# Kernel tuning notes

Measured on AMD Instinct MI355X. Metric: run time of the kernel, lower is better.

The kernel has to match this reference:

```python
import numpy as np
import jax
import jax.numpy as jnp
from jax import lax


D_MODEL = 2048
BATCH = 4
SEQ = 2048
DEPTH = 1

GLA_HEADS = 4
GLA_DK = D_MODEL // 2
GLA_DV = D_MODEL
GLA_HK = GLA_DK // GLA_HEADS
GLA_HV = GLA_DV // GLA_HEADS
GLA_GATE_RANK = 16
GLA_TAU = 16.0
GLA_CHUNK = 64

NSA_HEADS = 16
NSA_KV_HEADS = 4
NSA_GROUP = NSA_HEADS // NSA_KV_HEADS
NSA_HD = D_MODEL // NSA_HEADS
CMP_STRIDE = 16
CMP_LEN = 2 * CMP_STRIDE
CMP_HIDDEN = 256
SLC_BLOCK = 64
SLC_TOPN = 16
WINDOW = 512
NSA_Q_BLOCK = 32

D_FF = ((8 * D_MODEL // 3 + 255) // 256) * 256

IN_SPLIT_SIZES = (GLA_DK, GLA_DK, GLA_DV, GLA_DV, GLA_GATE_RANK,
                  NSA_HEADS * NSA_HD, 6 * NSA_KV_HEADS * NSA_HD, 3 * NSA_HEADS,
                  2 * D_MODEL)
IN_WIDTH = sum(IN_SPLIT_SIZES)

NEG_INF = -1e30
RMS_EPS = 1e-6


def rms_norm(x, g):
    xf = x.astype(jnp.float32)
    y = xf * lax.rsqrt(jnp.mean(xf * xf, axis=-1, keepdims=True) + RMS_EPS)
    return (y * g.astype(jnp.float32)).astype(x.dtype)


def masked_softmax(s, valid):
    s = jnp.where(valid, s.astype(jnp.float32), NEG_INF)
    return jnp.where(valid, jax.nn.softmax(s, axis=-1), 0.0)


def gla_mixer(q, k, v, r, gate_lr, w_gate, b_gate, norm_g):
    B, S, _ = q.shape
    C = GLA_CHUNK
    n = S // C
    H = GLA_HEADS
    f32 = jnp.float32
    log_a = jax.nn.log_sigmoid((gate_lr @ w_gate + b_gate).astype(f32)) / GLA_TAU

    def heads(t, d):
        return t.astype(f32).reshape(B, n, C, H, d).transpose(0, 3, 1, 2, 4)

    qh = heads(q, GLA_HK) * (GLA_HK ** -0.5)
    kh = heads(k, GLA_HK)
    vh = heads(v, GLA_HV)
    b = jnp.cumsum(heads(log_a, GLA_HK), axis=3)
    b_last = b[:, :, :, -1:]
    q_dec = qh * jnp.exp(b)
    k_dec = kh * jnp.exp(-b)
    k_end = kh * jnp.exp(b_last - b)
    causal = jnp.tril(jnp.ones((C, C), dtype=bool))
    attn = jnp.where(causal, jnp.einsum('bhncd,bhnsd->bhncs', q_dec, k_dec), 0.0)
    o_intra = jnp.einsum('bhncs,bhnse->bhnce', attn, vh)

    def step(state, inp):
        q_c, k_c, v_c, decay = inp
        o = jnp.einsum('bhcd,bhde->bhce', q_c, state)
        state = decay[..., None] * state + jnp.einsum('bhcd,bhce->bhde', k_c, v_c)
        return state, o

    xs = (jnp.moveaxis(q_dec, 2, 0), jnp.moveaxis(k_end, 2, 0), jnp.moveaxis(vh, 2, 0),
          jnp.moveaxis(jnp.exp(b_last[:, :, :, 0]), 2, 0))
    state0 = jnp.zeros((B, H, GLA_HK, GLA_HV), f32)
    _, o_inter = lax.scan(step, state0, xs)
    o = o_intra + jnp.moveaxis(o_inter, 0, 2)
    o = o.transpose(0, 2, 3, 1, 4).reshape(B, S, H, GLA_HV)
    o = rms_norm(o, norm_g) * jax.nn.silu(r.astype(f32).reshape(B, S, H, GLA_HV))
    return o.reshape(B, S, GLA_DV).astype(q.dtype)


def compress_blocks(t, pe, w1, w2):
    b, hk, s, hd = t.shape
    chunks = t.reshape(b, hk, s // CMP_STRIDE, CMP_STRIDE, hd)
    blocks = jnp.concatenate([chunks[:, :, :-1], chunks[:, :, 1:]], axis=3) + pe
    flat = blocks.reshape(b, hk, blocks.shape[2], CMP_LEN * hd)
    return jax.nn.silu(flat @ w1) @ w2


def cmp_to_slc_weights(n_cmp, n_slc):
    c0 = np.arange(n_cmp)[:, None] * CMP_STRIDE
    s0 = np.arange(n_slc)[None, :] * SLC_BLOCK
    ov = np.clip(np.minimum(c0 + CMP_LEN, s0 + SLC_BLOCK) - np.maximum(c0, s0), 0, None)
    return jnp.asarray(ov / CMP_LEN, dtype=jnp.float32)


def nsa_mixer(q, kv, gate_logits, pe_k, w_ck1, w_ck2, pe_v, w_cv1, w_cv2):
    B, S, _ = q.shape
    Hk, G, hd, Q = NSA_KV_HEADS, NSA_GROUP, NSA_HD, NSA_Q_BLOCK
    qh = q.reshape(B, S, Hk, G, hd).transpose(0, 2, 3, 1, 4) * (hd ** -0.5)
    kvh = kv.reshape(B, S, 6, Hk, hd).transpose(2, 0, 3, 1, 4)
    k_c_raw, v_c_raw, k_s, v_s, k_w, v_w = (kvh[i] for i in range(6))
    k_cmp = compress_blocks(k_c_raw, pe_k, w_ck1, w_ck2)
    v_cmp = compress_blocks(v_c_raw, pe_v, w_cv1, w_cv2)
    n_cmp = k_cmp.shape[2]
    n_slc = S // SLC_BLOCK
    top_n = min(SLC_TOPN, n_slc)
    m_cs = cmp_to_slc_weights(n_cmp, n_slc)
    cmp_end = jnp.arange(n_cmp) * CMP_STRIDE + CMP_LEN - 1
    blk = jnp.arange(n_slc)
    k_sb = k_s.reshape(B, Hk, n_slc, SLC_BLOCK, hd)
    v_sb = v_s.reshape(B, Hk, n_slc, SLC_BLOCK, hd)
    pad = ((0, 0), (0, 0), (WINDOW, 0), (0, 0))
    k_wp = jnp.pad(k_w, pad)
    v_wp = jnp.pad(v_w, pad)
    gates = jax.nn.sigmoid(gate_logits.astype(jnp.float32)).reshape(B, S, 3, Hk, G).transpose(2, 0, 3, 4, 1)
    gather = jax.vmap(jax.vmap(lambda blocks, idx: blocks[idx]))

    def block(i):
        start = i * Q
        t = start + jnp.arange(Q)
        qb = lax.dynamic_slice_in_dim(qh, start, Q, axis=3)
        s_c = jnp.einsum('bhgqd,bhcd->bhgqc', qb, k_cmp)
        p_c = masked_softmax(s_c, cmp_end[None, :] <= t[:, None])
        o_c = jnp.einsum('bhgqc,bhcd->bhgqd', p_c, v_cmp)
        imp = jnp.einsum('bhgqc,cn->bhqn', p_c, m_cs)
        cur = t[:, None] // SLC_BLOCK
        forced = (blk[None, :] == 0) | (blk[None, :] == cur) | (blk[None, :] == cur - 1)
        imp = jnp.where(forced, jnp.inf, imp)
        imp = jnp.where(blk[None, :] * SLC_BLOCK <= t[:, None], imp, -jnp.inf)
        _, idx = lax.top_k(imp, top_n)
        k_sel = gather(k_sb, idx)
        v_sel = gather(v_sb, idx)
        pos = idx[..., None] * SLC_BLOCK + jnp.arange(SLC_BLOCK)
        valid_sel = (pos <= t[:, None, None])[:, :, None].reshape(B, Hk, 1, Q, top_n * SLC_BLOCK)
        s_s = jnp.einsum('bhgqd,bhqnkd->bhgqnk', qb, k_sel).reshape(B, Hk, G, Q, top_n * SLC_BLOCK)
        p_s = masked_softmax(s_s, valid_sel)
        o_s = jnp.einsum('bhgqm,bhqmd->bhgqd', p_s, v_sel.reshape(B, Hk, Q, top_n * SLC_BLOCK, hd))
        k_win = lax.dynamic_slice_in_dim(k_wp, start, Q + WINDOW, axis=2)
        v_win = lax.dynamic_slice_in_dim(v_wp, start, Q + WINDOW, axis=2)
        kpos = start - WINDOW + jnp.arange(Q + WINDOW)
        valid_w = (kpos[None, :] <= t[:, None]) & (kpos[None, :] > t[:, None] - WINDOW) & (kpos[None, :] >= 0)
        s_w = jnp.einsum('bhgqd,bhkd->bhgqk', qb, k_win)
        p_w = masked_softmax(s_w, valid_w)
        o_w = jnp.einsum('bhgqk,bhkd->bhgqd', p_w, v_win)
        gb = lax.dynamic_slice_in_dim(gates, start, Q, axis=4)[..., None]
        return gb[0] * o_c + gb[1] * o_s + gb[2] * o_w

    out = lax.map(block, jnp.arange(S // Q))
    out = out.transpose(1, 0, 4, 2, 3, 5).reshape(B, S, NSA_HEADS * hd)
    return out.astype(q.dtype)


def setup_inputs(seed: int = 0) -> dict:
    key = jax.random.key(seed)
    ks = jax.random.split(key, 24)
    L = DEPTH
    f32 = jnp.float32

    def nrm(k, shape, fan_in):
        return jax.random.normal(k, shape, f32) * (fan_in ** -0.5)

    def gain(k, shape):
        return 1.0 + 0.02 * jax.random.normal(k, shape, f32)

    cin = CMP_LEN * NSA_HD
    return {
        'x': jax.random.normal(ks[0], (BATCH, SEQ, D_MODEL), f32),
        'g_mix': gain(ks[1], (L, D_MODEL)),
        'w_in': nrm(ks[2], (L, D_MODEL, IN_WIDTH), D_MODEL),
        'w_gla_gate': nrm(ks[3], (L, GLA_GATE_RANK, GLA_DK), GLA_GATE_RANK),
        'b_gla_gate': 0.1 * jax.random.normal(ks[4], (L, GLA_DK), f32),
        'g_gla_out': gain(ks[5], (L, GLA_HV)),
        'pe_cmp_k': 0.1 * jax.random.normal(ks[6], (L, CMP_LEN, NSA_HD), f32),
        'w_cmp_k1': nrm(ks[7], (L, cin, CMP_HIDDEN), cin),
        'w_cmp_k2': nrm(ks[8], (L, CMP_HIDDEN, NSA_HD), CMP_HIDDEN),
        'pe_cmp_v': 0.1 * jax.random.normal(ks[9], (L, CMP_LEN, NSA_HD), f32),
        'w_cmp_v1': nrm(ks[10], (L, cin, CMP_HIDDEN), cin),
        'w_cmp_v2': nrm(ks[11], (L, CMP_HIDDEN, NSA_HD), CMP_HIDDEN),
        'w_proj_gla': nrm(ks[12], (L, GLA_DV, D_MODEL), GLA_DV),
        'w_proj_nsa': nrm(ks[13], (L, NSA_HEADS * NSA_HD, D_MODEL), NSA_HEADS * NSA_HD),
        'w_out': nrm(ks[14], (L, D_MODEL, D_MODEL), D_MODEL),
        'g_ffn': gain(ks[15], (L, D_MODEL)),
        'w_ffn_gate': nrm(ks[16], (L, D_MODEL, D_FF), D_MODEL),
        'w_ffn_up': nrm(ks[17], (L, D_MODEL, D_FF), D_MODEL),
        'w_ffn_down': nrm(ks[18], (L, D_FF, D_MODEL), D_FF),
        'g_final': gain(ks[19], (D_MODEL,)),
    }


def reference(x, g_mix, w_in, w_gla_gate, b_gla_gate, g_gla_out, pe_cmp_k, w_cmp_k1, w_cmp_k2,
              pe_cmp_v, w_cmp_v1, w_cmp_v2, w_proj_gla, w_proj_nsa, w_out, g_ffn,
              w_ffn_gate, w_ffn_up, w_ffn_down, g_final):
    split_points = [int(v) for v in np.cumsum(IN_SPLIT_SIZES)[:-1]]
    for l in range(DEPTH):
        h = rms_norm(x, g_mix[l])
        z = h @ w_in[l]
        gq, gk, gv, gr, glr, nq, nkv, ngate, mgate = jnp.split(z, split_points, axis=-1)
        o_gla = gla_mixer(gq, gk, gv, gr, glr, w_gla_gate[l], b_gla_gate[l], g_gla_out[l])
        o_nsa = nsa_mixer(nq, nkv, ngate, pe_cmp_k[l], w_cmp_k1[l], w_cmp_k2[l],
                          pe_cmp_v[l], w_cmp_v1[l], w_cmp_v2[l])
        gate_a, gate_b = jnp.split(jax.nn.sigmoid(mgate), 2, axis=-1)
        merged = gate_a * (o_gla @ w_proj_gla[l]) + gate_b * (o_nsa @ w_proj_nsa[l])
        x = x + merged @ w_out[l]
        h = rms_norm(x, g_ffn[l])
        x = x + (jax.nn.silu(h @ w_ffn_gate[l]) * (h @ w_ffn_up[l])) @ w_ffn_down[l]
    return rms_norm(x, g_final)
```

## Files before the change

kernel.hip:

```cpp
#include <hip/hip_runtime.h>
#include <hip/hip_cooperative_groups.h>
#include <cstdio>
#include <cstdint>
namespace cg = cooperative_groups;
#define MK_N_LAUNCHES 1
#define REPEAT_MASK 0
namespace pg8 {
#define PG8_LAS __attribute__((address_space(3)))
typedef unsigned short bf16_t;
typedef short bf16x8 __attribute__((ext_vector_type(8)));
typedef float f32x4 __attribute__((ext_vector_type(4)));
typedef unsigned u32x4 __attribute__((ext_vector_type(4)));
constexpr int BM = 256, BK = 64, HALF = 128, HTB = HALF * BK * 2  , STAGE_BYTES = 8 * HTB, NXCD = 8, WGM = 8;

__host__ __device__ __forceinline__ int lds_byte(int r, int c) { const int st = (r >> 4) * 2 + (c >> 5), rr = r & 15, cc = c & 31, ob = rr * 64 + cc * 2; return st * 1024 + (ob ^ (((ob >> 9) & 1) << 5)); }
__host__ __device__ __forceinline__ void stage_rc(int b, int& R, int& C) { const int st = b / 1024, sb = b % 1024, swz = sb ^ (((sb >> 9) & 1) << 5); R = (st >> 1) * 16 + swz / 64; C = (st & 1) * 32 + (swz % 64) / 2; }
__host__ __device__ __forceinline__ int perm32(int rho) { const int n = rho >> 4, i = rho & 15; return 8 * (i >> 2) + 4 * n + (i & 3); }

struct Unit { int pm, pn; };
struct Gemm { const bf16_t* A; const bf16_t* Bt; int M, N, K; };

struct StaticOrder {
    int nM, nN, nwg, G, c;
    __host__ __device__ void init(int M, int N, int G_, int c_) { nM = M / BM; nN = N / BM; nwg = nM * nN; G = G_; c = c_; }
// ... 420 lines not shown
        for (int s = 0; s < 8; ++s) acc = MFMA32(fa[0][s], fb[0][s], acc);
        const int t2 = (tk + 2 < 32) ? tk + 2 : 0;
#pragma unroll
        for (int s = 0; s < 8; ++s) { fa[0][s] = *(const bf16x8*)(ap + (size_t)t2 * ZW + 16 * s); fb[0][s] = *(const bf16x8*)(bp + t2 * 128 + 16 * s); }
#pragma unroll
        for (int s = 0; s < 8; ++s) acc = MFMA32(fa[1][s], fb[1][s], acc);
    }
    { const float bs = bias1[which * 256 + 32 * w + r];
#pragma unroll
      for (int i = 0; i < 16; ++i) { const int row = (i & 3) + 8 * (i >> 2) + 4 * hh; const float v = acc[i] + bs; hid[row * 264 + 32 * w + r] = (bf16)f2bf(v * sigm(v)); } }
    __syncthreads();
    if (w < 4) {
        f32x16 o; for (int i = 0; i < 16; ++i) o[i] = 0.f;
        const bf16* b2 = W2T + ((size_t)which * 128 + 32 * w + r) * 256 + 8 * hh;
#pragma unroll
        for (int s = 0; s < 16; ++s) { const bf16x8 a = *(const LAS bf16x8*)(hid + r * 264 + 16 * s + 8 * hh); const bf16x8 bb = *(const bf16x8*)(b2 + 16 * s); o = MFMA32(a, bb, o); }
        const int d = 32 * w + r;
        if (which == 0) {
#pragma unroll
            for (int i = 0; i < 16; ++i) { const int cc = 32 * j + (i & 3) + 8 * (i >> 2) + 4 * hh; KC[(((size_t)b * 4 + hk) * 128 + cc) * 128 + d] = (bf16)f2bf(o[i]); }
        } else {
#pragma unroll
            for (int a4 = 0; a4 < 4; ++a4) { v2u wv; wv.x = pk2(o[4 * a4], o[4 * a4 + 1]); wv.y = pk2(o[4 * a4 + 2], o[4 * a4 + 3]);
                *(v2u*)(VCT + (((size_t)b * 4 + hk) * 128 + d) * 128 + 32 * j + 8 * a4 + 4 * hh) = wv; }
        }
    }
    __syncthreads();
}
DI void vt_item(Frame& F, int item) {
    const bf16* Z = (const bf16*)(F.ws + WS_Z);
    const int dhalf = item & 1, tile = (item >> 1) & 31, hk = (item >> 6) & 3, b = (item >> 8) & 3, which = item >> 10;
    bf16* VT = (bf16*)(F.ws + (which ? WS_VTW : WS_VTS));
    LAS bf16* scr = (LAS bf16*)(F.lds + F.wave * 8448);
    const int lane = F.lane;
    const bf16* src = Z + ((size_t)b * SEQ + tile * 64) * ZW + ZNKV + (3 + 2 * which) * 512 + hk * 128 + dhalf * 64;
#pragma unroll
    for (int p = 0; p < 8; ++p) { const int tok = 8 * p + (lane >> 3), d8 = (lane & 7) * 8; const v4u v = *(const v4u*)(src + (size_t)tok * ZW + d8);
        LAS unsigned* dst = (LAS unsigned*)(scr + tok * 66 + d8); dst[0] = v.x; dst[1] = v.y; dst[2] = v.z; dst[3] = v.w; }
    LDS_WAIT();
#pragma unroll
    for (int p = 0; p < 8; ++p) { const int d = 8 * p + (lane >> 3), t8 = (lane & 7) * 8; unsigned short e[8];
#pragma unroll
        for (int q = 0; q < 8; ++q) e[q] = scr[(t8 + q) * 66 + d];
        v4u o; o.x = e[0] | ((unsigned)e[1] << 16); o.y = e[2] | ((unsigned)e[3] << 16); o.z = e[4] | ((unsigned)e[5] << 16); o.w = e[6] | ((unsigned)e[7] << 16);
        *(v4u*)(VT + (((size_t)b * 4 + hk) * 128 + dhalf * 64 + d) * SEQ + tile * 64 + t8) = o; }
    LDS_WAIT();
}
DI void p2_prep(Frame& F) {
    const int gw = F.bid * 8 + F.wave;
    if (F.G == 256) {
        if (F.bid < 128) { n1_item(F, F.bid); __syncthreads(); for (int it = gw; it < 2048; it += 1024) vt_item(F, it); }
        else { for (int k = 0; k < 4; ++k) g1_item(F, (F.bid - 128) * 4 + k); }
    } else {
        for (int it = F.bid; it < 128 + 512; it += F.G) { if (it < 128) n1_item(F, it); else g1_item(F, it - 128); }
        __syncthreads();
        for (int it = gw; it < 2048; it += F.G * 8) vt_item(F, it);
    }
}

template <int NT>
DI void g2_item(Frame& F, int item) {
    constexpr int DV = 32 * NT, NJ = 16 / NT, ST_BYTES = DV * 264 * 2;
    const bf16* Z = (const bf16*)(F.ws + WS_Z);
    const bf16* QD = (const bf16*)(F.ws + WS_QD); const bf16* KET = (const bf16*)(F.ws + WS_KET); const bf16* ATT = (const bf16*)(F.ws + WS_ATT); const float* DECAY = (const float*)(F.ws + WS_DECAY);
    float* O = F.out;
    const int bh = item / NJ, js = item % NJ, b = bh >> 2, h = bh & 3;
    LAS bf16* ST = (LAS bf16*)(F.lds);
    LAS bf16* VT = (LAS bf16*)(F.lds + ST_BYTES);
    const int tid = F.tid, w = F.wave, fr = F.lane & 15, fq = F.lane >> 4, mt = w >> 1, nt0 = (w & 1) * NT;
    for (int e = tid; e < ST_BYTES / 4; e += 512) ((LAS unsigned*)ST)[e] = 0u;
    f32x4 Sacc[2][2 * NT];
#pragma unroll
    for (int a = 0; a < 2; ++a)
#pragma unroll
        for (int c2 = 0; c2 < 2 * NT; ++c2) Sacc[a][c2] = (f32x4){0.f, 0.f, 0.f, 0.f};
    const int vtok = tid >> 3, vd4 = (tid & 7) * 4 * NT;
    const size_t vcol = ZGV + h * 512 + DV * js;
    v2u vv_n[NT]; bf16x8 aatt_n[2], aqd_n[8], aket_n[2][2]; f32x4 dec_n[2];
#define G2_LOAD(cc) do { const size_t itemc_ = (size_t)bh * 32 + (cc), t0_ = (size_t)b * SEQ + (cc) * 64; \
        _Pragma("unroll") for (int q = 0; q < NT; ++q) vv_n[q] = *(const v2u*)(Z + (t0_ + vtok) * ZW + vcol + vd4 + 4 * q); \
        _Pragma("unroll") for (int s = 0; s < 2; ++s) aatt_n[s] = *(const bf16x8*)(ATT + itemc_ * 4096 + (16 * mt + fr) * 64 + 32 * s + 8 * fq); \
        _Pragma("unroll") for (int s = 0; s < 8; ++s) aqd_n[s] = *(const bf16x8*)(QD + (t0_ + 16 * mt + fr) * 1024 + h * 256 + 32 * s + 8 * fq); \
        _Pragma("unroll") for (int mi = 0; mi < 2; ++mi) { \
            _Pragma("unroll") for (int s = 0; s < 2; ++s) aket_n[mi][s] = *(const bf16x8*)(KET + (itemc_ * 256 + 32 * w + 16 * mi + fr) * 64 + 32 * s + 8 * fq); \
            dec_n[mi] = *(const f32x4*)(DECAY + itemc_ * 256 + 32 * w + 16 * mi + 4 * fq); } } while (0)
    G2_LOAD(0);
    f32x4 o_prev[NT];
#pragma unroll
    for (int q = 0; q < NT; ++q) o_prev[q] = (f32x4){0.f, 0.f, 0.f, 0.f};
    for (int c = 0; c < 32; ++c) {
        const size_t t0 = (size_t)b * SEQ + c * 64;
        v2u vv[NT];
#pragma unroll
        for (int q = 0; q < NT; ++q) vv[q] = vv_n[q];
        bf16x8 aatt[2], aqd[8], aket[2][2]; f32x4 dec[2];
#pragma unroll
        for (int s = 0; s < 2; ++s) aatt[s] = aatt_n[s];
#pragma unroll
        for (int s = 0; s < 8; ++s) aqd[s] = aqd_n[s];
#pragma unroll
        for (int mi = 0; mi < 2; ++mi) { aket[mi][0] = aket_n[mi][0]; aket[mi][1] = aket_n[mi][1]; dec[mi] = dec_n[mi]; }
        if (c > 0) {
#pragma unroll
            for (int q = 0; q < NT; ++q)
#pragma unroll
                for (int jj = 0; jj < 4; ++jj) O[(t0 - 64 + 16 * mt + 4 * fq + jj) * 2048 + h * 512 + DV * js + 16 * (nt0 + q) + fr] = o_prev[q][jj]; }
        if (c + 1 < 32) G2_LOAD(c + 1);
#pragma unroll
        for (int q = 0; q < NT; ++q) {
            VT[(vd4 + 4 * q + 0) * 72 + vtok] = (bf16)(vv[q].x & 0xffffu); VT[(vd4 + 4 * q + 1) * 72 + vtok] = (bf16)(vv[q].x >> 16);
            VT[(vd4 + 4 * q + 2) * 72 + vtok] = (bf16)(vv[q].y & 0xffffu); VT[(vd4 + 4 * q + 3) * 72 + vtok] = (bf16)(vv[q].y >> 16); }
        BAR_LDS();
#pragma unroll
        for (int q = 0; q < NT; ++q) { const int nt = nt0 + q; f32x4 o = {0.f, 0.f, 0.f, 0.f};
#pragma unroll
            for (int s = 0; s < 2; ++s) { const bf16x8 bb = *(const LAS bf16x8*)(VT + (16 * nt + fr) * 72 + 32 * s + 8 * fq); o = MFMA16(aatt[s], bb, o); }
#pragma unroll
            for (int s = 0; s < 8; ++s) { const bf16x8 bb = *(const LAS bf16x8*)(ST + (16 * nt + fr) * 264 + 32 * s + 8 * fq); o = MFMA16(aqd[s], bb, o); }
            o_prev[q] = o; }
#pragma unroll
        for (int mi = 0; mi < 2; ++mi)
#pragma unroll
            for (int ni = 0; ni < 2 * NT; ++ni) { f32x4 a = Sacc[mi][ni] * dec[mi];
#pragma unroll
                for (int s = 0; s < 2; ++s) { const bf16x8 bb = *(const LAS bf16x8*)(VT + (16 * ni + fr) * 72 + 32 * s + 8 * fq); a = MFMA16(aket[mi][s], bb, a); }
                Sacc[mi][ni] = a; }
        BAR_LDS();
#pragma unroll
        for (int mi = 0; mi < 2; ++mi)
#pragma unroll
            for (int ni = 0; ni < 2 * NT; ++ni) { v2u wv; wv.x = pk2(Sacc[mi][ni][0], Sacc[mi][ni][1]); wv.y = pk2(Sacc[mi][ni][2], Sacc[mi][ni][3]);
                *(LAS v2u*)(ST + (16 * ni + fr) * 264 + 32 * w + 16 * mi + 4 * fq) = wv; }
    }
    { const size_t t0 = (size_t)b * SEQ + 31 * 64;
#pragma unroll
      for (int q = 0; q < NT; ++q)
#pragma unroll
          for (int jj = 0; jj < 4; ++jj) O[(t0 + 16 * mt + 4 * fq + jj) * 2048 + h * 512 + DV * js + 16 * (nt0 + q) + fr] = o_prev[q][jj]; }
    BAR_LDS();
}
#undef G2_LOAD

DI void gla_out_row(Frame& F, int rowh) {
    const bf16* Z = (const bf16*)(F.ws + WS_Z); bf16* OG = (bf16*)(F.ws + WS_BUFB);
    const int t = rowh >> 2, h = rowh & 3, lane = F.lane;
    const f32x4* op = (const f32x4*)(F.out + (size_t)t * 2048 + h * 512) + lane;
    const f32x4 a = op[0], bq = op[64];
    float s = (a.x * a.x + a.y * a.y) + (a.z * a.z + a.w * a.w) + (bq.x * bq.x + bq.y * bq.y) + (bq.z * bq.z + bq.w * bq.w);
    const float rs = rsqrtf(wave_sum(s) * (1.f / 512.f) + RMS_EPS);
#pragma unroll
    for (int q = 0; q < 2; ++q) { const f32x4 v = q ? bq : a; const f32x4 g = ((const f32x4*)F.g_gla_out)[lane + 64 * q];
        const v2u rw = *(const v2u*)(Z + (size_t)t * ZW + ZGR + h * 512 + 4 * lane + 256 * q);
        const float r0 = blo(rw.x), r1 = bhi(rw.x), r2 = blo(rw.y), r3 = bhi(rw.y);
        v2u w; w.x = pk2(v.x * rs * g.x * (r0 * sigm(r0)), v.y * rs * g.y * (r1 * sigm(r1))); w.y = pk2(v.z * rs * g.z * (r2 * sigm(r2)), v.w * rs * g.w * (r3 * sigm(r3)));
        *(v2u*)(OG + (size_t)t * 2048 + h * 512 + 4 * lane + 256 * q) = w; }
}
DI int pi_key(int r) { return (r & ~12) | ((r & 4) << 1) | ((r & 8) >> 1); }

constexpr int KB_PITCH = 272, VB_PITCH = 144, KB_BYTES = 64 * KB_PITCH, KV_BUF = KB_BYTES + 128 * VB_PITCH;
constexpr int NSA_X = 2 * KV_BUF;
constexpr int NSA_IMPR = KV_BUF  , NSA_MSK = NSA_X + 69632, NSA_END = NSA_MSK + 256;
static_assert(NSA_END <= LDS_BYTES, "NSA LDS map");
struct TileRegs { v4u k[2], v[2]; };
DI void tile_gload(TileRegs& R, const bf16* kg, size_t kpitch, const bf16* vg, size_t vpitch, int tid) {
#pragma unroll
    for (int j = 0; j < 2; ++j) { const int c = tid + 512 * j;
        R.k[j] = *(const v4u*)(kg + (size_t)(c >> 4) * kpitch + (c & 15) * 8); R.v[j] = *(const v4u*)(vg + (size_t)(c >> 3) * vpitch + (c & 7) * 8); }
}
DI void tile_sstore(const TileRegs& R, LAS unsigned char* buf, int tid) {
#pragma unroll
    for (int j = 0; j < 2; ++j) { const int c = tid + 512 * j;
        *(LAS v4u*)(buf + (c >> 4) * KB_PITCH + (c & 15) * 16) = R.k[j]; *(LAS v4u*)(buf + KB_BYTES + (c >> 3) * VB_PITCH + (c & 7) * 16) = R.v[j]; }
}
DI void qk_lds(f32x16& x0, f32x16& x1, const LAS unsigned char* kb, const bf16x8 (&qf)[8]) {
#pragma unroll
    for (int i = 0; i < 16; ++i) { x0[i] = 0.f; x1[i] = 0.f; }
#pragma unroll
    for (int s = 0; s < 8; ++s) { const bf16x8 a0 = *(const LAS bf16x8*)(kb + 32 * s); const bf16x8 a1 = *(const LAS bf16x8*)(kb + 32 * KB_PITCH + 32 * s);
        x0 = MFMA32(a0, qf[s], x0); x1 = MFMA32(a1, qf[s], x1); }
}
DI void pv_lds(f32x16 (&o)[4], const f32x16& p0, const f32x16& p1, const LAS unsigned char* vb) {
#pragma unroll
    for (int mt = 0; mt < 2; ++mt)
#pragma unroll
        for (int s2 = 0; s2 < 2; ++s2) { const f32x16& p = mt ? p1 : p0;
            const bf16x8 pf = pack8(p[8 * s2], p[8 * s2 + 1], p[8 * s2 + 2], p[8 * s2 + 3], p[8 * s2 + 4], p[8 * s2 + 5], p[8 * s2 + 6], p[8 * s2 + 7]);
#pragma unroll
            for (int dt = 0; dt < 4; ++dt) { const bf16x8 a = *(const LAS bf16x8*)(vb + (32 * dt) * VB_PITCH + (32 * mt + 16 * s2) * 2); o[dt] = MFMA32(a, pf, o[dt]); } }
}
DI void softmax_step(f32x16& x0, f32x16& x1, float& m, float& l, f32x16 (&o)[4], bool rowok, float CS) {
    float mx = fmaxf(x0[0], x1[0]);
#pragma unroll
    for (int i = 1; i < 16; ++i) mx = fmaxf(mx, fmaxf(x0[i], x1[i]));
    mx = rowok ? mx : -INFINITY;
    mx = fmaxf(mx, __shfl_xor(mx, 32));
    const float mnew = fmaxf(m, mx);
    const bool need = (mnew - m) > 62.0f;
    if (__any(need)) {
        const float m2 = need ? mnew : m; const float alpha = __builtin_amdgcn_exp2f((m - m2) * CS); m = m2; l *= alpha;
#pragma unroll
        for (int dt = 0; dt < 4; ++dt) o[dt] = o[dt] * alpha;
    }
    const float negmc = rowok ? -m * CS : -INFINITY;
    float ps0 = 0.f, ps1 = 0.f;
#pragma unroll
    for (int i = 0; i < 16; ++i) { x0[i] = __builtin_amdgcn_exp2f(__builtin_fmaf(x0[i], CS, negmc)); x1[i] = __builtin_amdgcn_exp2f(__builtin_fmaf(x1[i], CS, negmc)); ps0 += x0[i]; ps1 += x1[i]; }
    l += ps0 + ps1;
}

DI void nsa_item(Frame& F, int item) {
    const bf16* Z = (const bf16*)(F.ws + WS_Z);
    const bf16* KC = (const bf16*)(F.ws + WS_KC); const bf16* VCT = (const bf16*)(F.ws + WS_VCT); const bf16* VTS = (const bf16*)(F.ws + WS_VTS); const bf16* VTW = (const bf16*)(F.ws + WS_VTW);
    bf16* ON = (bf16*)(F.ws + WS_ON);
    const int qt = item & 31, hk = (item >> 5) & 3, b = item >> 7;
    int tid = F.tid; asm volatile("" : "+v"(tid));
    const int w = F.wave, lane = tid & 63, r = lane & 31, hh = lane >> 5, g = w >> 1, th = w & 1;
    const int head = hk * 4 + g, tl = 32 * th + r  , t = 64 * qt + tl;
    const size_t trow = (size_t)b * SEQ + t;
    LAS unsigned char* buf0 = F.lds; LAS unsigned char* buf1 = F.lds + KV_BUF;
    LAS float* part = (LAS float*)(F.lds + NSA_X);
    LAS unsigned* oacc = (LAS unsigned*)(F.lds + NSA_X);
// ... 27 lines not shown
        for (int i = 0; i < 16; ++i) o[dt][i] = 0.f;
    BAR_LDS();
    {
        const int cmax = (t - 31) >> 4;
        float mx = -1e30f, ps = 0.f;
#pragma unroll 1
        for (int T = 0; T < 2; ++T) { f32x16 x0, x1; qk_lds(x0, x1, (T ? buf1 : buf0) + kboff, qf); float mm = -1e30f;
#pragma unroll
            for (int i = 0; i < 16; ++i) { const int cb = 64 * T + 16 * (i >> 3) + 8 * hh + (i & 7);
                x0[i] = (cb <= cmax) ? x0[i] * CS : -INFINITY; x1[i] = (cb + 32 <= cmax) ? x1[i] * CS : -INFINITY; mm = fmaxf(mm, fmaxf(x0[i], x1[i])); }
            mm = fmaxf(mm, __shfl_xor(mm, 32));
            const float mnew = fmaxf(mx, mm); float s = 0.f;
#pragma unroll
            for (int i = 0; i < 16; ++i) s += exp2f(x0[i] - mnew) + exp2f(x1[i] - mnew);
            ps = ps * exp2f(mx - mnew) + s; mx = mnew; }
        ps += __shfl_xor(ps, 32);
        const float inv = ps > 0.f ? 1.0f / ps : 0.f;
        LAS float* prow = part + ((size_t)(g * 64 + tl) * 34) * 2;
        asm volatile("" : "+v"(prow));
#pragma unroll 1
        for (int T = 0; T < 2; ++T) { f32x16 x0, x1; qk_lds(x0, x1, (T ? buf1 : buf0) + kboff, qf);
#pragma unroll
            for (int i = 0; i < 16; ++i) { const int cb = 64 * T + 16 * (i >> 3) + 8 * hh + (i & 7);
                const float s0 = (cb <= cmax) ? x0[i] * CS : -INFINITY, s1 = (cb + 32 <= cmax) ? x1[i] * CS : -INFINITY; x0[i] = exp2f(s0 - mx) * inv; x1[i] = exp2f(s1 - mx) * inv; }
#pragma unroll
            for (int mt = 0; mt < 2; ++mt)
#pragma unroll
                for (int s2 = 0; s2 < 2; ++s2) { const f32x16& p = mt ? x1 : x0;
                    const int n0 = 16 * T + 8 * mt + 4 * s2 + 2 * hh;
                    const float A = (p[8 * s2] + p[8 * s2 + 1]) + (p[8 * s2 + 2] + 0.5f * p[8 * s2 + 3]);
                    const float Bv = (0.5f * p[8 * s2 + 3] + p[8 * s2 + 4]) + (p[8 * s2 + 5] + p[8 * s2 + 6]) + 0.5f * p[8 * s2 + 7];
                    const float Cv = 0.5f * p[8 * s2 + 7];
                    prow[(n0) * 2] = A; prow[(n0 + 1) * 2] = Bv; prow[(n0 + 2) * 2 + 1] = Cv; }
            pv_lds(o, x0, x1, (T ? buf1 : buf0) + vboff); }
#pragma unroll
        for (int dt = 0; dt < 4; ++dt) o[dt] = o[dt] * gate_c;
    }
    BAR_LDS();
    tile_sstore(R, buf0, tid);
#pragma unroll
    for (int k4 = 0; k4 < 4; ++k4) { const int e = tid + 512 * k4, tok = e >> 5, n = e & 31; float s = 0.f;
#pragma unroll
        for (int gg = 0; gg < 4; ++gg) { const LAS float* pp = part + ((size_t)(gg * 64 + tok) * 34 + n) * 2; s += pp[0] + pp[1]; }
        impr[tok * 33 + n] = s; }
    BAR_LDS();
    if (qt < 16) { if (tid < 64) msk[tid] = (2u << qt) - 1u; }
    else {
#pragma unroll
        for (int k4 = 0; k4 < 4; ++k4) { const int e = tid + 512 * k4, tok = e >> 5, n = e & 31;
            if (n == 0) __hip_atomic_fetch_or(&msk[tok], 1u | (1u << qt) | (1u << (qt - 1)), __ATOMIC_RELAXED, __HIP_MEMORY_SCOPE_WORKGROUP);
            else if (n <= qt - 2) { const float v = impr[tok * 33 + n]; int rank = 0;
                for (int m2 = 1; m2 <= qt - 2; ++m2) { const float u = impr[tok * 33 + m2]; rank += (u > v || (u == v && m2 < n)) ? 1 : 0; }
                if (rank < 13) __hip_atomic_fetch_or(&msk[tok], 1u << n, __ATOMIC_RELAXED, __HIP_MEMORY_SCOPE_WORKGROUP); } }
    }
    BAR_LDS();
    const unsigned mymask = msk[tl];
#pragma unroll
    for (int dt = 0; dt < 4; ++dt)
#pragma unroll
        for (int i = 0; i < 16; i += 2) oacc_l[(dt * 8 + (i >> 1)) * 64] = pk2(o[dt][i], o[dt][i + 1]);
#pragma unroll
    for (int dt = 0; dt < 4; ++dt)
#pragma unroll
        for (int i = 0; i < 16; ++i) o[dt][i] = 0.f;
    float m = -1e30f, l = 0.f;
    for (int i = 0; i < ntile; ++i) {
        if (i + 1 < ntile) { const int i1 = i + 1; const bool br = i1 >= nsel; const int n1 = br ? wlo + (i1 - nsel) : i1;
            tile_gload(R, (br ? kwin : ksel) + (size_t)(64 * n1) * ZW, ZW, (br ? vwin : vsel) + 64 * n1, SEQ, tid); }
        if (i == nsel) {
            l += __shfl_xor(l, 32);
            const float f = l > 0.f ? gate_s / l : 0.f;
#pragma unroll
            for (int dt = 0; dt < 4; ++dt)
#pragma unroll
                for (int i2 = 0; i2 < 16; i2 += 2) { LAS unsigned* ap = oacc_l + (dt * 8 + (i2 >> 1)) * 64; const unsigned pw = *ap;
                    *ap = pk2(blo(pw) + f * o[dt][i2], bhi(pw) + f * o[dt][i2 + 1]); o[dt][i2] = 0.f; o[dt][i2 + 1] = 0.f; }
            m = -1e30f; l = 0.f;
        }
        const bool win = i >= nsel; const int n = win ? wlo + (i - nsel) : i;
        LAS unsigned char* bufc = (i & 1) ? buf1 : buf0;
        f32x16 x0, x1; qk_lds(x0, x1, bufc + kboff, qf);
        const bool rowok = win ? true : (((mymask >> n) & 1u) != 0u);
        if (n == qt || (win && n == qt - 8)) {
            const int lim = t - 64 * n, lo_lim = win ? lim - 512 : -100000;
#pragma unroll
            for (int i2 = 0; i2 < 16; ++i2) { const int kk = 16 * (i2 >> 3) + 8 * hh + (i2 & 7);
                x0[i2] = (kk <= lim && kk > lo_lim) ? x0[i2] : -INFINITY; x1[i2] = (kk + 32 <= lim && kk + 32 > lo_lim) ? x1[i2] : -INFINITY; }
        }
        softmax_step(x0, x1, m, l, o, rowok, CS);
        pv_lds(o, x0, x1, bufc + vboff);
        if (i + 1 < ntile) tile_sstore(R, (i & 1) ? buf0 : buf1, tid);
        BAR_LDS();
    }
    {
        l += __shfl_xor(l, 32);
        const float f = l > 0.f ? gate_w / l : 0.f;
        bf16* op = ON + trow * 2048 + head * 128 + 4 * hh;
#pragma unroll
        for (int dt = 0; dt < 4; ++dt)
#pragma unroll
            for (int a4 = 0; a4 < 4; ++a4) { const unsigned p0 = oacc_l[(dt * 8 + 2 * a4) * 64], p1 = oacc_l[(dt * 8 + 2 * a4 + 1) * 64];
                v2u wv; wv.x = pk2(blo(p0) + f * o[dt][4 * a4], bhi(p0) + f * o[dt][4 * a4 + 1]); wv.y = pk2(blo(p1) + f * o[dt][4 * a4 + 2], bhi(p1) + f * o[dt][4 * a4 + 3]);
                *(v2u*)(op + 32 * dt + 8 * a4) = wv; }
    }
    BAR_LDS();
}
DI int queue_next(Frame& F, unsigned* ctr) {
    LAS int* slot = (LAS int*)(F.lds + LDS_BYTES - 128);
    if (F.tid == 0) *slot = (int)atomicAdd(ctr, 1u);
    BAR_LDS(); const int v = *slot; BAR_LDS();
    return v;
}
DI void p3_scan_nsa(Frame& F) {
    for (int it = F.bid; it < 128; it += F.G) g2_item<2>(F, it);
    unsigned* ctr = (unsigned*)(F.ws + WS_CTL + 8192);
#pragma unroll 1
    for (;;) { const int it = queue_next(F, ctr); if (it >= 512) break; nsa_item(F, (it & 15) * 32 + (31 - (it >> 4))); }
}
DI void p4_gla_out(Frame& F) {
    const int gw = F.bid * 8 + F.wave, NGW = F.G * 8;
    for (int rh = gw; rh < MTOK * 4; rh += NGW) gla_out_row(F, rh);
}

#define XB_TMO      128
#define XB_XCNT(j)  (256  + 64 * (j))
#define XB_XSUB(j)  (1280 + 64 * (j))
#define XB_XGEN(j)  (2304 + 64 * (j))
#define XB_TOP      3328
#define XB_TOPGEN   3392
#define XCD_BAR_WORDS 3456
#define XB_SPIN_CAP (1u << 18)

__device__ __forceinline__ unsigned xb_ld(unsigned* p)              { return __hip_atomic_load(p, __ATOMIC_RELAXED, __HIP_MEMORY_SCOPE_AGENT); }
__device__ __forceinline__ unsigned xb_add(unsigned* p, unsigned v) { return __hip_atomic_fetch_add(p, v, __ATOMIC_RELAXED, __HIP_MEMORY_SCOPE_AGENT); }
__device__ __forceinline__ unsigned xb_xcc_id() { return (unsigned)__builtin_amdgcn_s_getreg((3 << 11) | 20) & 0xFu; }
#define XB_SPIN(cond, bar) do { unsigned _sp = 0; while (cond) { __builtin_amdgcn_s_sleep(1); \
    if ((++_sp & 255u) == 0u) { if (xb_ld(&(bar)[XB_TMO])) break; if (_sp > XB_SPIN_CAP) { atomicAdd(&(bar)[XB_TMO], 1u); break; } } } } while (0)
struct XcdBarrier {
    unsigned* bar; unsigned x;
    volatile LAS unsigned* st;
};

__device__ __forceinline__ XcdBarrier xcd_barrier_post(unsigned* bar, volatile LAS unsigned* st) {
    XcdBarrier b; b.bar = bar; b.x = xb_xcc_id(); b.st = st;
    if (threadIdx.x == 0) (void)xb_add(&bar[XB_XCNT(b.x)], 1u);
    return b;
}
__device__ __forceinline__ void xcd_barrier_complete(unsigned* bar, unsigned x, unsigned& nloc, unsigned& nx) {
// ... 45 lines not shown
constexpr int N_PHASES = 11;
__global__ void __launch_bounds__(512, 2) hybrid_fwd(Args args) {
    extern __shared__ __attribute__((aligned(16))) unsigned char lds_raw[];
    Frame F;
    F.lds = (LAS unsigned char*)lds_raw;
    F.tid = threadIdx.x; F.lane = F.tid & 63; F.wave = __builtin_amdgcn_readfirstlane(F.tid >> 6); F.G = gridDim.x; F.bid = blockIdx.x;
    F.x = args.in[0]; F.g_mix = args.in[1]; F.w_in = args.in[2]; F.w_gla_gate = args.in[3]; F.b_gla_gate = args.in[4]; F.g_gla_out = args.in[5];
    F.pe_k = args.in[6]; F.w_ck1 = args.in[7]; F.w_ck2 = args.in[8]; F.pe_v = args.in[9]; F.w_cv1 = args.in[10]; F.w_cv2 = args.in[11];
    F.w_pg = args.in[12]; F.w_pn = args.in[13]; F.w_out = args.in[14]; F.g_ffn = args.in[15]; F.w_fg = args.in[16]; F.w_fu = args.in[17]; F.w_fd = args.in[18]; F.g_final = args.in[19];
    F.out = args.out; F.ws = args.ws;
    const int lo = args.ph_lo, hi = args.ph_hi;
    volatile LAS unsigned* bst = (volatile LAS unsigned*)(F.lds + LDS_BYTES - 64);
    if (F.tid < 16) bst[F.tid] = 0u;
    __syncthreads();
    XcdBarrier xbar = xcd_barrier_post((unsigned*)(F.ws + WS_CTL + 65536), bst);
    if (lo < 0) cg::this_grid().sync();
    typedef pg8::bf16_t pb;
#ifndef PH_MASK
#define PH_MASK 0x7ff
#endif
#define IN(k) (((PH_MASK >> (k)) & 1) && lo <= (k) && (k) < hi)
#ifndef REPEAT_MASK
#define REPEAT_MASK 0
#endif
#define NREP(k) (1 + ((REPEAT_MASK >> (k)) & 1))
#define SEAM(k) do { if (IN(k) && IN((k) + 1)) xcd_barrier(xbar); } while (0)
    if (IN(0)) { for (int rep = 0; rep < NREP(0); ++rep) p0_prologue(F, rep == 0); } SEAM(0);
    if (IN(1)) for (int rep = 0; rep < NREP(1); ++rep) {
        pg8::Gemm g{(const pb*)(F.ws + WS_BUFA), (const pb*)(F.ws + WS_WINT), MTOK, ZW, DM}; pg8::StaticOrder S; S.init(MTOK, ZW, F.G, F.bid);
        pg8::EpiBf16Plain E{(pb*)(F.ws + WS_Z), ZW};
        pg8::gemm_phase<pg8::EpiBf16Plain, pg8::StaticOrder, true, true>(F.lds, g, S, E);
    } SEAM(1);
    if (IN(2)) { for (int rep = 0; rep < NREP(2); ++rep) p2_prep(F); } SEAM(2);
    if (IN(3)) { p3_scan_nsa(F); } SEAM(3);
    if (IN(4)) { p4_gla_out(F); } SEAM(4);
    if (IN(5)) {
        { pg8::Gemm g{(const pb*)(F.ws + WS_BUFB), (const pb*)(F.ws + WS_WPG), MTOK, DM, DM}; pg8::StaticOrder S; S.init(MTOK, DM, F.G, F.bid);
          pg8::EpiGate<false> E{(pb*)(F.ws + WS_MERGED), (const pb*)(F.ws + WS_Z) + ZMG, DM, ZW};
          pg8::gemm_phase<pg8::EpiGate<false>, pg8::StaticOrder, true, true>(F.lds, g, S, E); }
        { pg8::Gemm g{(const pb*)(F.ws + WS_ON), (const pb*)(F.ws + WS_WPN), MTOK, DM, DM}; pg8::StaticOrder S; S.init(MTOK, DM, F.G, F.bid);
          pg8::EpiGate<true> E{(pb*)(F.ws + WS_MERGED), (const pb*)(F.ws + WS_Z) + ZMG + 2048, DM, ZW};
          pg8::gemm_phase<pg8::EpiGate<true>, pg8::StaticOrder, true, true>(F.lds, g, S, E); }
    } SEAM(5);
    if (IN(6)) {
        pg8::Gemm g{(const pb*)(F.ws + WS_MERGED), (const pb*)(F.ws + WS_WOUT), MTOK, DM, DM}; pg8::StaticOrder S; S.init(MTOK, DM, F.G, F.bid);
        pg8::EpiResF32 E{F.x, F.out, DM};
        pg8::gemm_phase<pg8::EpiResF32, pg8::StaticOrder, true, true>(F.lds, g, S, E);
    } SEAM(6);
    if (IN(7)) { for (int rep = 0; rep < NREP(7); ++rep) p7_norm_ffnw(F); } SEAM(7);
    if (IN(8)) for (int rep = 0; rep < NREP(8); ++rep) {
        pg8::Gemm g{(const pb*)(F.ws + WS_BUFB), (const pb*)(F.ws + WS_WGU), MTOK, 2 * DFF, DM}; pg8::StaticOrder S; S.init(MTOK, 2 * DFF, F.G, F.bid);
        pg8::EpiSwiGLU E{(pb*)(F.ws + WS_ACT), DFF};
        pg8::gemm_phase<pg8::EpiSwiGLU, pg8::StaticOrder, true, true>(F.lds, g, S, E);
    } SEAM(8);
    if (IN(9)) {
        pg8::Gemm g{(const pb*)(F.ws + WS_ACT), (const pb*)(F.ws + WS_WD), MTOK, DM, DFF}; pg8::StaticOrder S; S.init(MTOK, DM, F.G, F.bid);
        pg8::EpiResF32 E{F.out, F.out, DM};
        pg8::gemm_phase<pg8::EpiResF32, pg8::StaticOrder, true, true>(F.lds, g, S, E);
    } SEAM(9);
    if (IN(10)) { p10_final(F); }
#undef IN
#undef SEAM
}

extern "C" void kernel_launch(void* const* d_in, const int* in_sizes, int n_in, void* d_out, int out_size, void* d_ws, size_t ws_size, hipStream_t stream) {
    static int grid = 0;
    if (grid == 0) {
// ... 24 lines not shown
```

Measured before the change: 1.678 ms.

## Software-pipeline LDS fragment loads against MFMAs in GLA scan and NSA attention

Restructures the inner loops of the GLA chunk scan and the NSA QK/PV routines so LDS fragment reads are issued ahead into double-buffered registers, with sched_barriers separating loads from MFMA bursts. The scan now stores each chunk's output immediately instead of carrying it to the next iteration, and loads the decay just in time rather than prefetching it. It also adds opaque asm on lane/tid to stop the compiler rematerialising them, and a per-repeat queue counter for phase 3. The aim is to hide LDS latency behind matrix work, at the cost of higher register pressure and possibly less freedom for the scheduler.

```diff
diff --git a/kernel.hip b/kernel.hip
--- a/kernel.hip
+++ b/kernel.hip
@@ -476,7 +476,7 @@
     const int dhalf = item & 1, tile = (item >> 1) & 31, hk = (item >> 6) & 3, b = (item >> 8) & 3, which = item >> 10;
     bf16* VT = (bf16*)(F.ws + (which ? WS_VTW : WS_VTS));
     LAS bf16* scr = (LAS bf16*)(F.lds + F.wave * 8448);
-    const int lane = F.lane;
+    int lane = F.lane; asm volatile("" : "+v"(lane));
     const bf16* src = Z + ((size_t)b * SEQ + tile * 64) * ZW + ZNKV + (3 + 2 * which) * 512 + hk * 128 + dhalf * 64;
 #pragma unroll
     for (int p = 0; p < 8; ++p) { const int tok = 8 * p + (lane >> 3), d8 = (lane & 7) * 8; const v4u v = *(const v4u*)(src + (size_t)tok * ZW + d8);
@@ -511,7 +511,8 @@
     const int bh = item / NJ, js = item % NJ, b = bh >> 2, h = bh & 3;
     LAS bf16* ST = (LAS bf16*)(F.lds);
     LAS bf16* VT = (LAS bf16*)(F.lds + ST_BYTES);
-    const int tid = F.tid, w = F.wave, fr = F.lane & 15, fq = F.lane >> 4, mt = w >> 1, nt0 = (w & 1) * NT;
+    int tid = F.tid; asm volatile("" : "+v"(tid));
+    const int w = F.wave, fr = tid & 15, fq = (tid >> 4) & 3, mt = w >> 1, nt0 = (w & 1) * NT;
     for (int e = tid; e < ST_BYTES / 4; e += 512) ((LAS unsigned*)ST)[e] = 0u;
     f32x4 Sacc[2][2 * NT];
 #pragma unroll
@@ -520,18 +521,15 @@
         for (int c2 = 0; c2 < 2 * NT; ++c2) Sacc[a][c2] = (f32x4){0.f, 0.f, 0.f, 0.f};
     const int vtok = tid >> 3, vd4 = (tid & 7) * 4 * NT;
     const size_t vcol = ZGV + h * 512 + DV * js;
-    v2u vv_n[NT]; bf16x8 aatt_n[2], aqd_n[8], aket_n[2][2]; f32x4 dec_n[2];
+    v2u vv_n[NT]; bf16x8 aatt_n[2], aqd_n[8], aket_n[2][2];
 #define G2_LOAD(cc) do { const size_t itemc_ = (size_t)bh * 32 + (cc), t0_ = (size_t)b * SEQ + (cc) * 64; \
         _Pragma("unroll") for (int q = 0; q < NT; ++q) vv_n[q] = *(const v2u*)(Z + (t0_ + vtok) * ZW + vcol + vd4 + 4 * q); \
         _Pragma("unroll") for (int s = 0; s < 2; ++s) aatt_n[s] = *(const bf16x8*)(ATT + itemc_ * 4096 + (16 * mt + fr) * 64 + 32 * s + 8 * fq); \
         _Pragma("unroll") for (int s = 0; s < 8; ++s) aqd_n[s] = *(const bf16x8*)(QD + (t0_ + 16 * mt + fr) * 1024 + h * 256 + 32 * s + 8 * fq); \
         _Pragma("unroll") for (int mi = 0; mi < 2; ++mi) { \
             _Pragma("unroll") for (int s = 0; s < 2; ++s) aket_n[mi][s] = *(const bf16x8*)(KET + (itemc_ * 256 + 32 * w + 16 * mi + fr) * 64 + 32 * s + 8 * fq); \
-            dec_n[mi] = *(const f32x4*)(DECAY + itemc_ * 256 + 32 * w + 16 * mi + 4 * fq); } } while (0)
+            } } while (0)
     G2_LOAD(0);
-    f32x4 o_prev[NT];
-#pragma unroll
-    for (int q = 0; q < NT; ++q) o_prev[q] = (f32x4){0.f, 0.f, 0.f, 0.f};
     for (int c = 0; c < 32; ++c) {
         const size_t t0 = (size_t)b * SEQ + c * 64;
         v2u vv[NT];
@@ -543,32 +541,53 @@
 #pragma unroll
         for (int s = 0; s < 8; ++s) aqd[s] = aqd_n[s];
 #pragma unroll
-        for (int mi = 0; mi < 2; ++mi) { aket[mi][0] = aket_n[mi][0]; aket[mi][1] = aket_n[mi][1]; dec[mi] = dec_n[mi]; }
-        if (c > 0) {
-#pragma unroll
-            for (int q = 0; q < NT; ++q)
-#pragma unroll
-                for (int jj = 0; jj < 4; ++jj) O[(t0 - 64 + 16 * mt + 4 * fq + jj) * 2048 + h * 512 + DV * js + 16 * (nt0 + q) + fr] = o_prev[q][jj]; }
+        for (int mi = 0; mi < 2; ++mi) { aket[mi][0] = aket_n[mi][0]; aket[mi][1] = aket_n[mi][1];
+            dec[mi] = *(const f32x4*)(DECAY + ((size_t)bh * 32 + c) * 256 + 32 * w + 16 * mi + 4 * fq); }
         if (c + 1 < 32) G2_LOAD(c + 1);
 #pragma unroll
         for (int q = 0; q < NT; ++q) {
             VT[(vd4 + 4 * q + 0) * 72 + vtok] = (bf16)(vv[q].x & 0xffffu); VT[(vd4 + 4 * q + 1) * 72 + vtok] = (bf16)(vv[q].x >> 16);
             VT[(vd4 + 4 * q + 2) * 72 + vtok] = (bf16)(vv[q].y & 0xffffu); VT[(vd4 + 4 * q + 3) * 72 + vtok] = (bf16)(vv[q].y >> 16); }
         BAR_LDS();
-#pragma unroll
-        for (int q = 0; q < NT; ++q) { const int nt = nt0 + q; f32x4 o = {0.f, 0.f, 0.f, 0.f};
-#pragma unroll
-            for (int s = 0; s < 2; ++s) { const bf16x8 bb = *(const LAS bf16x8*)(VT + (16 * nt + fr) * 72 + 32 * s + 8 * fq); o = MFMA16(aatt[s], bb, o); }
-#pragma unroll
-            for (int s = 0; s < 8; ++s) { const bf16x8 bb = *(const LAS bf16x8*)(ST + (16 * nt + fr) * 264 + 32 * s + 8 * fq); o = MFMA16(aqd[s], bb, o); }
-            o_prev[q] = o; }
-#pragma unroll
-        for (int mi = 0; mi < 2; ++mi)
-#pragma unroll
-            for (int ni = 0; ni < 2 * NT; ++ni) { f32x4 a = Sacc[mi][ni] * dec[mi];
-#pragma unroll
-                for (int s = 0; s < 2; ++s) { const bf16x8 bb = *(const LAS bf16x8*)(VT + (16 * ni + fr) * 72 + 32 * s + 8 * fq); a = MFMA16(aket[mi][s], bb, a); }
-                Sacc[mi][ni] = a; }
+        {
+            bf16x8 bvo[NT][2], bs[8];
+#pragma unroll
+            for (int q = 0; q < NT; ++q)
+#pragma unroll
+                for (int s = 0; s < 2; ++s) bvo[q][s] = *(const LAS bf16x8*)(VT + (16 * (nt0 + q) + fr) * 72 + 32 * s + 8 * fq);
+#pragma unroll
+            for (int s = 0; s < 8; ++s) bs[s] = *(const LAS bf16x8*)(ST + (16 * nt0 + fr) * 264 + 32 * s + 8 * fq);
+            __builtin_amdgcn_sched_barrier(0);
+#pragma unroll
+            for (int q = 0; q < NT; ++q) {
+                f32x4 oa = {0.f, 0.f, 0.f, 0.f}, ob = {0.f, 0.f, 0.f, 0.f};
+                oa = MFMA16(aatt[0], bvo[q][0], oa); ob = MFMA16(aatt[1], bvo[q][1], ob);
+#pragma unroll
+                for (int s = 0; s < 8; s += 2) { oa = MFMA16(aqd[s], bs[s], oa); ob = MFMA16(aqd[s + 1], bs[s + 1], ob); }
+                __builtin_amdgcn_sched_barrier(0);
+                if (q + 1 < NT) {
+#pragma unroll
+                    for (int s = 0; s < 8; ++s) bs[s] = *(const LAS bf16x8*)(ST + (16 * (nt0 + q + 1) + fr) * 264 + 32 * s + 8 * fq);
+                }
+                const f32x4 o = oa + ob;
+#pragma unroll
+                for (int jj = 0; jj < 4; ++jj) O[(t0 + 16 * mt + 4 * fq + jj) * 2048 + h * 512 + DV * js + 16 * (nt0 + q) + fr] = o[jj];
+                __builtin_amdgcn_sched_barrier(0);
+            }
+        }
+        {
+            bf16x8 bv[2 * NT][2];
+#pragma unroll
+            for (int ni = 0; ni < 2 * NT; ++ni)
+#pragma unroll
+                for (int s = 0; s < 2; ++s) bv[ni][s] = *(const LAS bf16x8*)(VT + (16 * ni + fr) * 72 + 32 * s + 8 * fq);
+            __builtin_amdgcn_sched_barrier(0);
+#pragma unroll
+            for (int mi = 0; mi < 2; ++mi)
+#pragma unroll
+                for (int ni = 0; ni < 2 * NT; ++ni) { f32x4 acc = Sacc[mi][ni] * dec[mi];
+                    acc = MFMA16(aket[mi][0], bv[ni][0], acc); acc = MFMA16(aket[mi][1], bv[ni][1], acc); Sacc[mi][ni] = acc; }
+        }
         BAR_LDS();
 #pragma unroll
         for (int mi = 0; mi < 2; ++mi)
@@ -576,11 +595,6 @@
             for (int ni = 0; ni < 2 * NT; ++ni) { v2u wv; wv.x = pk2(Sacc[mi][ni][0], Sacc[mi][ni][1]); wv.y = pk2(Sacc[mi][ni][2], Sacc[mi][ni][3]);
                 *(LAS v2u*)(ST + (16 * ni + fr) * 264 + 32 * w + 16 * mi + 4 * fq) = wv; }
     }
-    { const size_t t0 = (size_t)b * SEQ + 31 * 64;
-#pragma unroll
-      for (int q = 0; q < NT; ++q)
-#pragma unroll
-          for (int jj = 0; jj < 4; ++jj) O[(t0 + 16 * mt + 4 * fq + jj) * 2048 + h * 512 + DV * js + 16 * (nt0 + q) + fr] = o_prev[q][jj]; }
     BAR_LDS();
 }
 #undef G2_LOAD
@@ -616,21 +630,34 @@
     for (int j = 0; j < 2; ++j) { const int c = tid + 512 * j;
         *(LAS v4u*)(buf + (c >> 4) * KB_PITCH + (c & 15) * 16) = R.k[j]; *(LAS v4u*)(buf + KB_BYTES + (c >> 3) * VB_PITCH + (c & 7) * 16) = R.v[j]; }
 }
+#define QK_LOADG(g, bsel) do { fa[bsel][0] = *(const LAS bf16x8*)(kb + 64 * (g)); fa[bsel][1] = *(const LAS bf16x8*)(kb + 32 * KB_PITCH + 64 * (g)); \
+        fa[bsel][2] = *(const LAS bf16x8*)(kb + 64 * (g) + 32); fa[bsel][3] = *(const LAS bf16x8*)(kb + 32 * KB_PITCH + 64 * (g) + 32); } while (0)
 DI void qk_lds(f32x16& x0, f32x16& x1, const LAS unsigned char* kb, const bf16x8 (&qf)[8]) {
+    bf16x8 fa[2][4];
+    QK_LOADG(0, 0);
 #pragma unroll
     for (int i = 0; i < 16; ++i) { x0[i] = 0.f; x1[i] = 0.f; }
 #pragma unroll
-    for (int s = 0; s < 8; ++s) { const bf16x8 a0 = *(const LAS bf16x8*)(kb + 32 * s); const bf16x8 a1 = *(const LAS bf16x8*)(kb + 32 * KB_PITCH + 32 * s);
-        x0 = MFMA32(a0, qf[s], x0); x1 = MFMA32(a1, qf[s], x1); }
-}
-DI void pv_lds(f32x16 (&o)[4], const f32x16& p0, const f32x16& p1, const LAS unsigned char* vb) {
-#pragma unroll
-    for (int mt = 0; mt < 2; ++mt)
-#pragma unroll
-        for (int s2 = 0; s2 < 2; ++s2) { const f32x16& p = mt ? p1 : p0;
-            const bf16x8 pf = pack8(p[8 * s2], p[8 * s2 + 1], p[8 * s2 + 2], p[8 * s2 + 3], p[8 * s2 + 4], p[8 * s2 + 5], p[8 * s2 + 6], p[8 * s2 + 7]);
-#pragma unroll
-            for (int dt = 0; dt < 4; ++dt) { const bf16x8 a = *(const LAS bf16x8*)(vb + (32 * dt) * VB_PITCH + (32 * mt + 16 * s2) * 2); o[dt] = MFMA32(a, pf, o[dt]); } }
+    for (int g = 0; g < 4; ++g) {
+        if (g < 3) QK_LOADG(g + 1, (g + 1) & 1);
+        __builtin_amdgcn_sched_barrier(0);
+        x0 = MFMA32(fa[g & 1][0], qf[2 * g], x0); x1 = MFMA32(fa[g & 1][1], qf[2 * g], x1);
+        x0 = MFMA32(fa[g & 1][2], qf[2 * g + 1], x0); x1 = MFMA32(fa[g & 1][3], qf[2 * g + 1], x1);
+        __builtin_amdgcn_sched_barrier(0);
+    }
+}
+#define PV_LOADG(idx, bsel) do { _Pragma("unroll") for (int dt_ = 0; dt_ < 4; ++dt_) fv[bsel][dt_] = *(const LAS bf16x8*)(vb + (32 * dt_) * VB_PITCH + (32 * ((idx) >> 1) + 16 * ((idx) & 1)) * 2); } while (0)
+DI void pv_prefetch(bf16x8 (&fv)[2][4], const LAS unsigned char* vb) { PV_LOADG(0, 0); }
+DI void pv_lds(f32x16 (&o)[4], const f32x16& p0, const f32x16& p1, const LAS unsigned char* vb, bf16x8 (&fv)[2][4]) {
+#pragma unroll
+    for (int idx = 0; idx < 4; ++idx) { const int mt = idx >> 1, s2 = idx & 1; const f32x16& p = mt ? p1 : p0;
+        if (idx < 3) PV_LOADG(idx + 1, (idx + 1) & 1);
+        const bf16x8 pf = pack8(p[8 * s2], p[8 * s2 + 1], p[8 * s2 + 2], p[8 * s2 + 3], p[8 * s2 + 4], p[8 * s2 + 5], p[8 * s2 + 6], p[8 * s2 + 7]);
+        __builtin_amdgcn_sched_barrier(0);
+#pragma unroll
+        for (int dt = 0; dt < 4; ++dt) o[dt] = MFMA32(fv[idx & 1][dt], pf, o[dt]);
+        __builtin_amdgcn_sched_barrier(0);
+    }
 }
 DI void softmax_step(f32x16& x0, f32x16& x1, float& m, float& l, f32x16 (&o)[4], bool rowok, float CS) {
     float mx = fmaxf(x0[0], x1[0]);
@@ -724,7 +751,7 @@
                     const float Bv = (0.5f * p[8 * s2 + 3] + p[8 * s2 + 4]) + (p[8 * s2 + 5] + p[8 * s2 + 6]) + 0.5f * p[8 * s2 + 7];
                     const float Cv = 0.5f * p[8 * s2 + 7];
                     prow[(n0) * 2] = A; prow[(n0 + 1) * 2] = Bv; prow[(n0 + 2) * 2 + 1] = Cv; }
-            pv_lds(o, x0, x1, (T ? buf1 : buf0) + vboff); }
+            { bf16x8 fv[2][4]; pv_prefetch(fv, (T ? buf1 : buf0) + vboff); pv_lds(o, x0, x1, (T ? buf1 : buf0) + vboff, fv); } }
 #pragma unroll
         for (int dt = 0; dt < 4; ++dt) o[dt] = o[dt] * gate_c;
     }
@@ -779,8 +806,9 @@
             for (int i2 = 0; i2 < 16; ++i2) { const int kk = 16 * (i2 >> 3) + 8 * hh + (i2 & 7);
                 x0[i2] = (kk <= lim && kk > lo_lim) ? x0[i2] : -INFINITY; x1[i2] = (kk + 32 <= lim && kk + 32 > lo_lim) ? x1[i2] : -INFINITY; }
         }
+        bf16x8 fv[2][4]; pv_prefetch(fv, bufc + vboff);
         softmax_step(x0, x1, m, l, o, rowok, CS);
-        pv_lds(o, x0, x1, bufc + vboff);
+        pv_lds(o, x0, x1, bufc + vboff, fv);
         if (i + 1 < ntile) tile_sstore(R, (i & 1) ? buf0 : buf1, tid);
         BAR_LDS();
     }
@@ -803,9 +831,9 @@
     BAR_LDS(); const int v = *slot; BAR_LDS();
     return v;
 }
-DI void p3_scan_nsa(Frame& F) {
+DI void p3_scan_nsa(Frame& F, int rep) {
     for (int it = F.bid; it < 128; it += F.G) g2_item<2>(F, it);
-    unsigned* ctr = (unsigned*)(F.ws + WS_CTL + 8192);
+    unsigned* ctr = (unsigned*)(F.ws + WS_CTL + 8192) + 64 * rep;
 #pragma unroll 1
     for (;;) { const int it = queue_next(F, ctr); if (it >= 512) break; nsa_item(F, (it & 15) * 32 + (31 - (it >> 4))); }
 }
@@ -917,7 +945,7 @@
         pg8::gemm_phase<pg8::EpiBf16Plain, pg8::StaticOrder, true, true>(F.lds, g, S, E);
     } SEAM(1);
     if (IN(2)) { for (int rep = 0; rep < NREP(2); ++rep) p2_prep(F); } SEAM(2);
-    if (IN(3)) { p3_scan_nsa(F); } SEAM(3);
+    if (IN(3)) { for (int rep = 0; rep < NREP(3); ++rep) p3_scan_nsa(F, rep); } SEAM(3);
     if (IN(4)) { p4_gla_out(F); } SEAM(4);
     if (IN(5)) {
         { pg8::Gemm g{(const pb*)(F.ws + WS_BUFB), (const pb*)(F.ws + WS_WPG), MTOK, DM, DM}; pg8::StaticOrder S; S.init(MTOK, DM, F.G, F.bid);
```

After: 1.671 ms. About the same (-0.5%).
